# Kernel optimization log

Hardware: AMD Instinct MI355X
Metric: run time of the kernel (lower is better)

The kernel has to match this reference:

```python
"""One layer of a conditioned hybrid decoder trunk (post-norm, DeepNorm residual scaling).

Layer = [half-step SwiGLU FFN] -> [parallel token mixing: multi-scale causal pooling branch ||
sliding-window GQA-with-sinks branch, merged by per-channel sigmoid gates] -> [half-step SwiGLU FFN].
Each sub-layer: u = x * (1 + scale_c) + shift_c ; x <- LayerNorm(alpha * x + w * (1 + gate_c) * f(u)),
with w = 1/2 for the two macaron FFNs and w = 1 for the token-mixing sub-layer.

Inputs:  x (BATCH, SEQ, D_MODEL) float32, c (BATCH, D_MODEL) float32, per-layer weights stacked on a
leading DEPTH axis.  Output: (BATCH, SEQ, D_MODEL).
"""
import jax, jax.numpy as jnp
from jax import lax
import numpy as np

D_MODEL = 2048
BATCH = 4
SEQ = 4096
DEPTH = 1

N_Q_HEADS = 16
N_KV_HEADS = 4
HEAD_DIM = 64
Q_GROUP = N_Q_HEADS // N_KV_HEADS
ATTN_WIDTH = N_Q_HEADS * HEAD_DIM
KV_WIDTH = N_KV_HEADS * HEAD_DIM
WINDOW = 128
BLOCK = 128
ROPE_THETA = 500000.0
ROT_DIM = HEAD_DIM // 4
POOL_WINDOWS = (2, 4, 8, 16)
N_POOL_GROUPS = len(POOL_WINDOWS)
POOL_WIDTH = D_MODEL // 2
POOL_GROUP = POOL_WIDTH // N_POOL_GROUPS
N_BRANCHES = 2
IN_SPLITS = (POOL_WIDTH, ATTN_WIDTH, KV_WIDTH, KV_WIDTH, D_MODEL, D_MODEL)
IN_WIDTH = sum(IN_SPLITS)
D_FF = 5504
N_SUBLAYERS = 3
LN_EPS = 1e-5
DN_ALPHA = (2 * DEPTH) ** 0.25
DN_BETA = (8 * DEPTH) ** -0.25


def layer_norm(x, g, b):
    xf = x.astype(jnp.float32)
    mu = jnp.mean(xf, axis=-1, keepdims=True)
    var = jnp.mean(jnp.square(xf - mu), axis=-1, keepdims=True)
    y = (xf - mu) * lax.rsqrt(var + LN_EPS)
    return (y * g.astype(jnp.float32) + b.astype(jnp.float32)).astype(x.dtype)


def modulate(x, shift, scale):
    return x * (1.0 + scale[:, None, :]) + shift[:, None, :]


def swiglu(u, w_gu, w_down):
    a, b = jnp.split(u @ w_gu, 2, axis=-1)
    return (jax.nn.silu(a) * b) @ w_down


def rope_partial(t, cos, sin):
    half = ROT_DIM // 2
    t1 = t[..., :half]
    t2 = t[..., half:ROT_DIM]
    c = cos[None, :, None, :].astype(t.dtype)
    s = sin[None, :, None, :].astype(t.dtype)
    return jnp.concatenate([t1 * c - t2 * s, t2 * c + t1 * s, t[..., ROT_DIM:]], axis=-1)


def pool_mixer(xp, w_pool, pool_scale):
    B, S, _ = xp.shape
    groups = xp.reshape(B, S, N_POOL_GROUPS, POOL_GROUP)
    t1 = jnp.arange(S) + 1
    outs = []
    for gi, w in enumerate(POOL_WINDOWS):
        xg = groups[:, :, gi, :].astype(jnp.float32)
        cs = jnp.cumsum(xg, axis=1)
        lag = jnp.pad(cs, ((0, 0), (w, 0), (0, 0)))[:, :S]
        count = jnp.minimum(t1, w).astype(jnp.float32)[None, :, None]
        outs.append((cs - lag) / count - xg)
    pooled = jnp.stack(outs, axis=2).astype(xp.dtype)
    mixed = jnp.einsum('bsgc,gcd->bsgd', pooled, w_pool)
    return mixed.reshape(B, S, POOL_WIDTH) * pool_scale


def sliding_window_attention(q, k, v, sinks):
    B, S = q.shape[0], q.shape[1]
    nb = S // BLOCK
    qb = q.reshape(B, nb, BLOCK, N_KV_HEADS, Q_GROUP, HEAD_DIM)

    def with_prev(t):
        tb = t.reshape(B, nb, BLOCK, N_KV_HEADS, HEAD_DIM)
        prev = jnp.pad(tb[:, :-1], ((0, 0), (1, 0), (0, 0), (0, 0), (0, 0)))
        return jnp.concatenate([prev, tb], axis=2)

    kw = with_prev(k)
    vw = with_prev(v)
    s = jnp.einsum('bnqhgd,bnkhd->bnhgqk', qb, kw,
                   preferred_element_type=jnp.float32) * (HEAD_DIM ** -0.5)
    qi = jnp.arange(BLOCK)[:, None]
    kj = jnp.arange(2 * BLOCK)[None, :]
    diff = qi - kj + BLOCK
    kpos = jnp.arange(nb)[:, None, None] * BLOCK - BLOCK + kj[None]
    valid = (diff >= 0)[None] & (diff < WINDOW)[None] & (kpos >= 0)
    s = jnp.where(valid[None, :, None, None], s, -1e30)
    sink = sinks.astype(jnp.float32).reshape(1, 1, N_KV_HEADS, Q_GROUP, 1, 1)
    m = jnp.maximum(jnp.max(s, axis=-1, keepdims=True), sink)
    p = jnp.exp(s - m)
    probs = p / (jnp.sum(p, axis=-1, keepdims=True) + jnp.exp(sink - m))
    o = jnp.einsum('bnhgqk,bnkhd->bnqhgd', probs.astype(v.dtype), vw)
    return o.reshape(B, S, ATTN_WIDTH)


def setup_inputs(seed: int = 0) -> dict:
    key = jax.random.key(seed)
    ks = jax.random.split(key, 24)
    f32 = jnp.float32
    L, D = DEPTH, D_MODEL

    def nrm(k, shape, std):
        return jax.random.normal(k, shape, f32) * std

    x = jax.random.normal(ks[0], (BATCH, SEQ, D), f32)
    c = jax.random.normal(ks[1], (BATCH, D), f32)
    w_ada = nrm(ks[2], (L, D, N_SUBLAYERS * 3 * D), 0.2 * D ** -0.5)
    b_ada = nrm(ks[3], (L, N_SUBLAYERS * 3 * D), 0.01)
    ln_g = 1.0 + nrm(ks[4], (L, N_SUBLAYERS, D), 0.05)
    ln_b = nrm(ks[5], (L, N_SUBLAYERS, D), 0.01)
    w_ffn1_in = nrm(ks[6], (L, D, 2 * D_FF), DN_BETA * D ** -0.5)
    w_ffn1_out = nrm(ks[7], (L, D_FF, D), DN_BETA * D_FF ** -0.5)
    w_in = jnp.concatenate([
        nrm(ks[8], (L, D, POOL_WIDTH), D ** -0.5),
        nrm(ks[9], (L, D, ATTN_WIDTH), D ** -0.5),
        nrm(ks[10], (L, D, KV_WIDTH), D ** -0.5),
        nrm(ks[11], (L, D, KV_WIDTH), DN_BETA * D ** -0.5),
        nrm(ks[12], (L, D, N_BRANCHES * D), D ** -0.5),
    ], axis=-1)
    b_in = nrm(ks[13], (L, IN_WIDTH), 0.01)
    w_pool = nrm(ks[14], (L, N_POOL_GROUPS, POOL_GROUP, POOL_GROUP), POOL_GROUP ** -0.5)
    pool_scale = 1.0 + nrm(ks[15], (L, POOL_WIDTH), 0.1)
    sinks = nrm(ks[16], (L, N_Q_HEADS), 0.5)
    w_branch_a = nrm(ks[17], (L, POOL_WIDTH, D), DN_BETA * POOL_WIDTH ** -0.5)
    w_branch_b = nrm(ks[18], (L, ATTN_WIDTH, D), DN_BETA * ATTN_WIDTH ** -0.5)
    w_out = nrm(ks[19], (L, D, D), DN_BETA * D ** -0.5)
    w_ffn2_in = nrm(ks[20], (L, D, 2 * D_FF), DN_BETA * D ** -0.5)
    w_ffn2_out = nrm(ks[21], (L, D_FF, D), DN_BETA * D_FF ** -0.5)
    return {"x": x, "c": c, "w_ada": w_ada, "b_ada": b_ada, "ln_g": ln_g, "ln_b": ln_b,
            "w_ffn1_in": w_ffn1_in, "w_ffn1_out": w_ffn1_out, "w_in": w_in, "b_in": b_in,
            "w_pool": w_pool, "pool_scale": pool_scale, "sinks": sinks,
            "w_branch_a": w_branch_a, "w_branch_b": w_branch_b, "w_out": w_out,
            "w_ffn2_in": w_ffn2_in, "w_ffn2_out": w_ffn2_out}


def reference(x, c, w_ada, b_ada, ln_g, ln_b, w_ffn1_in, w_ffn1_out, w_in, b_in, w_pool,
              pool_scale, sinks, w_branch_a, w_branch_b, w_out, w_ffn2_in, w_ffn2_out):
    B, S, D = x.shape
    pos = jnp.arange(S, dtype=jnp.float32)
    inv_freq = ROPE_THETA ** (-jnp.arange(0, ROT_DIM, 2, dtype=jnp.float32) / ROT_DIM)
    ang = pos[:, None] * inv_freq[None, :]
    cos, sin = jnp.cos(ang), jnp.sin(ang)
    split_at = list(np.cumsum(IN_SPLITS)[:-1])
    c_act = jax.nn.silu(c)

    for l in range(DEPTH):
        mod = (c_act @ w_ada[l] + b_ada[l]).reshape(B, N_SUBLAYERS, 3, D)

        u = modulate(x, mod[:, 0, 0], mod[:, 0, 1])
        y = swiglu(u, w_ffn1_in[l], w_ffn1_out[l])
        x = layer_norm(DN_ALPHA * x + 0.5 * (1.0 + mod[:, 0, 2])[:, None, :] * y,
                       ln_g[l, 0], ln_b[l, 0])

        u = modulate(x, mod[:, 1, 0], mod[:, 1, 1])
        h = u @ w_in[l] + b_in[l]
        xp, q, k, v, gl_a, gl_b = jnp.split(h, split_at, axis=-1)
        q = rope_partial(q.reshape(B, S, N_Q_HEADS, HEAD_DIM), cos, sin)
        k = rope_partial(k.reshape(B, S, N_KV_HEADS, HEAD_DIM), cos, sin)
        v = v.reshape(B, S, N_KV_HEADS, HEAD_DIM)
        y_a = pool_mixer(xp, w_pool[l], pool_scale[l]) @ w_branch_a[l]
        y_b = sliding_window_attention(q, k, v, sinks[l]) @ w_branch_b[l]
        merged = jax.nn.sigmoid(gl_a) * y_a + jax.nn.sigmoid(gl_b) * y_b
        y = merged @ w_out[l]
        x = layer_norm(DN_ALPHA * x + (1.0 + mod[:, 1, 2])[:, None, :] * y,
                       ln_g[l, 1], ln_b[l, 1])

        u = modulate(x, mod[:, 2, 0], mod[:, 2, 1])
        y = swiglu(u, w_ffn2_in[l], w_ffn2_out[l])
        x = layer_norm(DN_ALPHA * x + 0.5 * (1.0 + mod[:, 2, 2])[:, None, :] * y,
                       ln_g[l, 2], ln_b[l, 2])
    return x
```

## Files before the change

### kernel.hip

```cpp
#include <hip/hip_runtime.h>
#include <hip/hip_cooperative_groups.h>
#include <cstdio>
#include <cstdint>
#include <cmath>
namespace cg = cooperative_groups;
#ifndef MK_ONE_LAUNCH
#define MK_ONE_LAUNCH 1
#endif
namespace pg8 {
#define PG8_LAS __attribute__((address_space(3)))
typedef unsigned short bf16_t;
typedef short bf16x8 __attribute__((ext_vector_type(8)));
typedef float f32x4 __attribute__((ext_vector_type(4)));
typedef unsigned u32x4 __attribute__((ext_vector_type(4)));
constexpr int BM = 256, BK = 64, HALF = 128, HTB = HALF * BK * 2  , STAGE_BYTES = 8 * HTB, NXCD = 8, WGM = 8;

__host__ __device__ __forceinline__ int lds_byte(int r, int c) { const int st = (r >> 4) * 2 + (c >> 5), rr = r & 15, cc = c & 31, ob = rr * 64 + cc * 2; return st * 1024 + (ob ^ (((ob >> 9) & 1) << 5)); }
__host__ __device__ __forceinline__ void stage_rc(int b, int& R, int& C) { const int st = b / 1024, sb = b % 1024, swz = sb ^ (((sb >> 9) & 1) << 5); R = (st >> 1) * 16 + swz / 64; C = (st & 1) * 32 + (swz % 64) / 2; }
__host__ __device__ __forceinline__ int perm32(int rho) { const int n = rho >> 4, i = rho & 15; return 8 * (i >> 2) + 4 * n + (i & 3); }

struct Unit { int pm, pn; };
struct Gemm { const bf16_t* A; const bf16_t* Bt; int lda, ldb, K; size_t a_pn_bytes; };

struct StaticOrder {
    int nM, nN, nwg, G, c;
    __host__ __device__ void init(int M, int N, int G_, int c_) { nM = M / BM; nN = N / BM; nwg = nM * nN; G = G_; c = c_; }
    __host__ __device__ bool next(int i, Unit& u) const {
        const long L = (long)i * G + c; if (L >= nwg) return false;
        int wgid = (int)L; { const int q = nwg / NXCD, r = nwg % NXCD, xcd = wgid % NXCD, off = wgid / NXCD; wgid = (xcd < r ? xcd * (q + 1) : r * (q + 1) + (xcd - r) * q) + off; }
        const int nig = WGM * nN, gid = wgid / nig, fm = gid * WGM, gsz = (nM - fm) < WGM ? (nM - fm) : WGM;
        u.pm = fm + ((wgid % nig) % gsz); u.pn = (wgid % nig) / gsz; return true;
    }
    __device__ __forceinline__ void a_ready(const Unit&) const {}
    __device__ __forceinline__ void done(const Unit&) const {}
};


template <class Epi, class Sched, bool ALIGN_EPI = false, bool SP2 = false>
__device__ __forceinline__ void gemm_phase(PG8_LAS unsigned char* lds, const Gemm g, const Sched& S, const Epi& E) {
    const int tid = threadIdx.x, wid = __builtin_amdgcn_readfirstlane(tid >> 6), lane = tid & 63, wr = wid >> 2, wc = wid & 3, fr = lane & 15, fq = lane >> 4;
    const int K = g.K, nt = K / BK;
    unsigned voffA[2], voffB[2];
#pragma unroll
    for (int i = 0; i < 2; ++i) { int R, C; stage_rc(tid * 16 + i * 8192, R, C); const int Rb = Epi::PERM ? ((R & ~31) + perm32(R & 31)) : R;
        voffA[i] = (unsigned)(R * g.lda + C) * 2u; voffB[i] = (unsigned)(Rb * g.ldb + C) * 2u; }
    const size_t kstep = (size_t)(BK * 2);
    const size_t hstepA = (size_t)HALF * g.lda * 2, hstepB = (size_t)HALF * g.ldb * 2;
    const size_t tstepA = 2 * hstepA, tstepB = 2 * hstepB;
    const unsigned ldsw = (unsigned)wid * 1024u;
    const int aoff = lds_byte(wr * 64 + fr, fq * 8), boff = lds_byte(wc * 32 + fr, fq * 8);
#define PG8_SA(b, h) (((b) * 2 + (h)) * HTB)
#define PG8_SB(b, h) ((4 + (b) * 2 + (h)) * HTB)
#define PG8_STAGE(bufoff, gbase, voff) do { _Pragma("unroll") for (int _i = 0; _i < 2; ++_i) \
        __builtin_amdgcn_global_load_lds((const unsigned*)((const char*)(gbase) + (voff)[_i]), (PG8_LAS unsigned*)(lds + (bufoff) + ldsw + _i * 8192), 16, 0, 0); } while (0)
#define PG8_LDA(dst, b, h) do { _Pragma("unroll") for (int m = 0; m < 4; ++m) _Pragma("unroll") for (int k = 0; k < 2; ++k) dst[m][k] = *(const PG8_LAS bf16x8*)(lds + PG8_SA(b, h) + aoff + m * 2048 + k * 1024); } while (0)
#define PG8_LDB(dst, b, h) do { _Pragma("unroll") for (int n = 0; n < 2; ++n) _Pragma("unroll") for (int k = 0; k < 2; ++k) dst[n][k] = *(const PG8_LAS bf16x8*)(lds + PG8_SB(b, h) + boff + n * 2048 + k * 1024); } while (0)
#define PG8_MMA(ai, bj, At, Bt) do { __builtin_amdgcn_s_setprio(1); _Pragma("unroll") for (int m = 0; m < 4; ++m) _Pragma("unroll") for (int n = 0; n < 2; ++n) _Pragma("unroll") for (int k = 0; k < 2; ++k) \
        acc[ai][bj][m][n] = __builtin_amdgcn_mfma_f32_16x16x32_bf16(Bt[n][k], At[m][k], acc[ai][bj][m][n], 0, 0, 0); __builtin_amdgcn_s_setprio(0); } while (0)
#define PG8_WAIT_V(n) asm volatile("s_waitcnt vmcnt(" #n ")" ::: "memory")
#define PG8_WAIT_L(n) asm volatile("s_waitcnt lgkmcnt(" #n ")" ::: "memory")
#define PG8_BAR __builtin_amdgcn_s_barrier()
#define PG8_SCHED __builtin_amdgcn_sched_barrier(0)
    Unit cur, nxt; int ui = 0;
    if (!S.next(0, cur)) return;
    f32x4 acc[2][2][4][2];
#pragma unroll
    for (int a = 0; a < 2; ++a)
#pragma unroll
        for (int b = 0; b < 2; ++b)
#pragma unroll
            for (int m = 0; m < 4; ++m)
#pragma unroll
                for (int n = 0; n < 2; ++n) acc[a][b][m][n] = (f32x4){0.f, 0.f, 0.f, 0.f};
    bf16x8 At[4][2], B0[2][2], B1[2][2];
    const char* cA = (const char*)g.A + (size_t)cur.pm * tstepA + (size_t)cur.pn * g.a_pn_bytes; const char* cB = (const char*)g.Bt + (size_t)cur.pn * tstepB;
    S.a_ready(cur);
    if constexpr (SP2) {
        PG8_STAGE(PG8_SB(0, 0), cB, voffB); PG8_STAGE(PG8_SB(0, 1), cB + hstepB, voffB); PG8_STAGE(PG8_SA(0, 0), cA, voffA); PG8_STAGE(PG8_SA(0, 1), cA + hstepA, voffA);
        if (wr == 1) PG8_BAR;
        PG8_WAIT_V(2); PG8_BAR;
        PG8_STAGE(PG8_SB(1, 0), cB + kstep, voffB); PG8_STAGE(PG8_SA(1, 0), cA + kstep, voffA); PG8_STAGE(PG8_SB(1, 1), cB + hstepB + kstep, voffB);
        PG8_WAIT_V(6); PG8_BAR;
    } else {
        PG8_STAGE(PG8_SB(0, 0), cB, voffB); PG8_STAGE(PG8_SA(0, 0), cA, voffA); PG8_STAGE(PG8_SB(0, 1), cB + hstepB, voffB); PG8_STAGE(PG8_SA(0, 1), cA + hstepA, voffA);
        if (wr == 1) PG8_BAR;
        PG8_WAIT_V(4); PG8_BAR;
        PG8_STAGE(PG8_SB(1, 0), cB + kstep, voffB); PG8_STAGE(PG8_SA(1, 0), cA + kstep, voffA); PG8_STAGE(PG8_SB(1, 1), cB + hstepB + kstep, voffB);
        PG8_WAIT_V(6); PG8_BAR;
    }
    for (;;) {
// ... 36 lines not shown
        if constexpr (ALIGN_EPI) { if (wr == 0) PG8_BAR; }
        if constexpr (!Epi::AFTER_DRAIN) { E(acc, cur, wr, wc, fr, fq); S.done(cur); }
        if (!has_next) break;
#pragma unroll
        for (int a = 0; a < 2; ++a)
#pragma unroll
            for (int b = 0; b < 2; ++b)
#pragma unroll
                for (int m = 0; m < 4; ++m)
#pragma unroll
                    for (int n = 0; n < 2; ++n) acc[a][b][m][n] = (f32x4){0.f, 0.f, 0.f, 0.f};
        cur = nxt; cA = nA; cB = nB; ++ui;
        if constexpr (ALIGN_EPI) { if (wr == 1) PG8_BAR; }
    }
    PG8_WAIT_V(0);
    if constexpr (!ALIGN_EPI) { if (wr == 0) PG8_BAR; }
    PG8_BAR;
    if constexpr (Epi::AFTER_DRAIN) { E.fused(acc, cur, wr, wc, fr, fq, lds, wid, lane); S.done(cur); }
#undef PG8_SA
#undef PG8_SB
#undef PG8_STAGE
#undef PG8_LDA
#undef PG8_LDB
#undef PG8_MMA
#undef PG8_WAIT_V
#undef PG8_WAIT_L
#undef PG8_BAR
#undef PG8_SCHED
}
}

namespace mk {
using pg8::bf16_t; using pg8::f32x4; using pg8::u32x4; using pg8::bf16x8; using pg8::Unit;
#define LAS __attribute__((address_space(3)))
typedef float f32x16 __attribute__((ext_vector_type(16)));
typedef short s16x4 __attribute__((ext_vector_type(4)));
typedef unsigned u32x2 __attribute__((ext_vector_type(2)));
typedef __bf16 bf16x2_t __attribute__((ext_vector_type(2)));
typedef float f32x2_t __attribute__((ext_vector_type(2)));

constexpr int D = 2048, BATCH = 4, SEQ = 4096, M = BATCH * SEQ, DFF = 5504, NGU = 2 * DFF, INW = 6656, PW = 1024, AW = 1024, KVW = 256, NMOD = 9 * D;
constexpr float ALPHA = 1.189207115002721f;
constexpr float LN_EPS = 1e-5f, LOG2E = 1.4426950408889634f;
constexpr int NWAVES = 8, NTHREADS = 512;
constexpr int LDS_BYTES = 147456;

constexpr size_t MiB = 1u << 20;
constexpr size_t WS_MOD = 0;
constexpr size_t WS_BAR = 384 * 1024, WS_BAR_BYTES = 16384;
constexpr size_t WS_ROPE = 512 * 1024;
constexpr size_t WS_WGU1 = 2 * MiB;
constexpr size_t WS_WD1 = WS_WGU1 + 43 * MiB;
constexpr size_t WS_WGU2 = WS_WD1 + 22 * MiB;
constexpr size_t WS_WD2 = WS_WGU2 + 43 * MiB;
constexpr size_t WS_WIN = WS_WD2 + 22 * MiB;
constexpr size_t WS_WP = WS_WIN + 26 * MiB;
constexpr size_t WS_WA = WS_WP + 1 * MiB;
constexpr size_t WS_WB = WS_WA + 4 * MiB;
constexpr size_t WS_WO = WS_WB + 4 * MiB;
constexpr size_t WS_U = WS_WO + 8 * MiB;
constexpr size_t WS_BIG = WS_U + 64 * MiB;
constexpr size_t WS_XP = WS_BIG, WS_Q = WS_XP + 32 * MiB, WS_K = WS_Q + 32 * MiB, WS_V = WS_K + 8 * MiB, WS_POOLED = WS_V + 8 * MiB, WS_MIXED = WS_POOLED + 32 * MiB, WS_O = WS_MIXED + 32 * MiB;
constexpr size_t WS_SGA = WS_BIG + 176 * MiB;
constexpr size_t WS_SGB = WS_SGA + 64 * MiB;
constexpr size_t WS_END = WS_SGB + 64 * MiB;
static_assert(WS_O + 32 * MiB <= WS_SGA && (size_t)M * DFF * 2 <= 176 * MiB && (size_t)D * DFF * 2 <= 22 * MiB, "ws map");

__device__ __forceinline__ unsigned pk_bf16(float lo, float hi) { f32x2_t v = {lo, hi}; bf16x2_t b = __builtin_convertvector(v, bf16x2_t); return __builtin_bit_cast(unsigned, b); }
__device__ __forceinline__ float bf_lo(unsigned w) { return __builtin_bit_cast(float, w << 16); }
__device__ __forceinline__ float bf_hi(unsigned w) { return __builtin_bit_cast(float, w & 0xffff0000u); }
__device__ __forceinline__ float sigmoid_f(float a) { return __builtin_amdgcn_rcpf(1.0f + __builtin_amdgcn_exp2f(-LOG2E * a)); }
__device__ __forceinline__ float silu_f(float a) { return a * sigmoid_f(a); }
__device__ __forceinline__ u32x4 pk8(const f32x4 v0, const f32x4 v1) { u32x4 w; w.x = pk_bf16(v0[0], v0[1]); w.y = pk_bf16(v0[2], v0[3]); w.z = pk_bf16(v1[0], v1[1]); w.w = pk_bf16(v1[2], v1[3]); return w; }

struct EpiSwiglu {
    static constexpr bool PERM = true, AFTER_DRAIN = false;
    bf16_t* H;
    __device__ __forceinline__ void operator()(const f32x4 (&acc)[2][2][4][2], const Unit& u, int wr, int wc, int fr, int fq) const {
        const int row0 = u.pm * 256 + wr * 64 + fr, col0 = u.pn * 128 + wc * 32 + 8 * fq;
#pragma unroll
        for (int ai = 0; ai < 2; ++ai)
#pragma unroll
            for (int m = 0; m < 4; ++m) { bf16_t* rowp = H + (size_t)(row0 + ai * 128 + m * 16) * DFF + col0;
                f32x4 h0, h1;
#pragma unroll
                for (int e = 0; e < 4; ++e) { h0[e] = silu_f(acc[ai][0][m][0][e]) * acc[ai][1][m][0][e]; h1[e] = silu_f(acc[ai][0][m][1][e]) * acc[ai][1][m][1][e]; }
                *(u32x4*)rowp = pk8(h0, h1); }
    }
};
struct EpiResid {
    static constexpr bool PERM = false, AFTER_DRAIN = false;
    const float* xin; float* zout; const float* gate; float w;
    __device__ __forceinline__ void operator()(const f32x4 (&acc)[2][2][4][2], const Unit& u, int wr, int wc, int fr, int fq) const {
        const int row0 = u.pm * 256 + wr * 64 + fr, col0 = u.pn * 256 + wc * 32 + 4 * fq;
        const float* gp = gate + (size_t)(u.pm >> 4) * NMOD + col0;
        f32x4 gv[2][2];
#pragma unroll
        for (int bj = 0; bj < 2; ++bj)
#pragma unroll
            for (int n = 0; n < 2; ++n) gv[bj][n] = (*(const f32x4*)(gp + bj * 128 + n * 16) + 1.0f) * w;
#pragma unroll
        for (int ai = 0; ai < 2; ++ai)
#pragma unroll
            for (int m = 0; m < 4; ++m) { const size_t off = (size_t)(row0 + ai * 128 + m * 16) * D + col0;
#pragma unroll
                for (int bj = 0; bj < 2; ++bj)
#pragma unroll
                    for (int n = 0; n < 2; ++n) { const f32x4 xv = *(const f32x4*)(xin + off + bj * 128 + n * 16);
                        *(f32x4*)(zout + off + bj * 128 + n * 16) = xv * ALPHA + gv[bj][n] * acc[ai][bj][m][n]; }
                asm volatile("" ::: "memory"); }
    }
};
struct EpiInProj {
    static constexpr bool PERM = true, AFTER_DRAIN = false;
    const float* bias; const float* rope; bf16_t *XP, *Q, *Kb, *Vb, *SGA, *SGB;
    __device__ __forceinline__ void operator()(const f32x4 (&acc)[2][2][4][2], const Unit& u, int wr, int wc, int fr, int fq) const {
        const int pn = u.pn; bf16_t* base; int ld, colt, mode; float sc = 1.f;
        if (pn < 4) { base = XP; ld = PW; colt = pn * 256; mode = 0; }
        else if (pn < 8) { base = Q; ld = AW; colt = (pn - 4) * 256; mode = 1; sc = 0.125f; }
        else if (pn == 8) { base = Kb; ld = KVW; colt = 0; mode = 1; }
        else if (pn == 9) { base = Vb; ld = KVW; colt = 0; mode = 0; }
        else if (pn < 18) { base = SGA; ld = D; colt = (pn - 10) * 256; mode = 2; }
        else { base = SGB; ld = D; colt = (pn - 18) * 256; mode = 2; }
        const int row0 = u.pm * 256 + wr * 64 + fr, col0 = colt + wc * 32 + 8 * fq, bcol0 = pn * 256 + wc * 32 + 8 * fq;
        f32x4 bv[2][2];
#pragma unroll
        for (int bj = 0; bj < 2; ++bj)
#pragma unroll
            for (int n = 0; n < 2; ++n) bv[bj][n] = *(const f32x4*)(bias + bcol0 + bj * 128 + 4 * n);
        const bool dorope = (mode == 1) && ((wc & 1) == 0);
        const float sg = (fq == 0) ? -1.f : 1.f;
#pragma unroll
        for (int ai = 0; ai < 2; ++ai)
#pragma unroll
            for (int m = 0; m < 4; ++m) { const int row = row0 + ai * 128 + m * 16;
                f32x4 c0 = {1.f, 1.f, 1.f, 1.f}, c1 = c0, s0 = {0.f, 0.f, 0.f, 0.f}, s1 = s0;
                if (dorope && fq < 2) { const float* rp = rope + (size_t)(row & (SEQ - 1)) * 16; c0 = *(const f32x4*)rp; c1 = *(const f32x4*)(rp + 4); s0 = *(const f32x4*)(rp + 8) * sg; s1 = *(const f32x4*)(rp + 12) * sg; }
#pragma unroll
                for (int bj = 0; bj < 2; ++bj) { f32x4 v0 = acc[ai][bj][m][0] + bv[bj][0], v1 = acc[ai][bj][m][1] + bv[bj][1];
                    if (dorope) { f32x4 p0, p1;
#pragma unroll
                        for (int e = 0; e < 4; ++e) { p0[e] = __shfl_xor(v0[e], 16); p1[e] = __shfl_xor(v1[e], 16); }
                        v0 = v0 * c0 + p0 * s0; v1 = v1 * c1 + p1 * s1; }
                    if (mode == 2) {
#pragma unroll
                        for (int e = 0; e < 4; ++e) { v0[e] = sigmoid_f(v0[e]); v1[e] = sigmoid_f(v1[e]); } }
                    v0 = v0 * sc; v1 = v1 * sc;
                    *(u32x4*)(base + (size_t)row * ld + col0 + bj * 128) = pk8(v0, v1); } }
    }
};
struct EpiPool {
    static constexpr bool PERM = true, AFTER_DRAIN = false;
    bf16_t* O; const float* scale;
    __device__ __forceinline__ void operator()(const f32x4 (&acc)[2][2][4][2], const Unit& u, int wr, int wc, int fr, int fq) const {
        const int row0 = u.pm * 256 + wr * 64 + fr, col0 = u.pn * 256 + wc * 32 + 8 * fq;
        f32x4 sv[2][2];
#pragma unroll
        for (int bj = 0; bj < 2; ++bj)
#pragma unroll
            for (int n = 0; n < 2; ++n) sv[bj][n] = *(const f32x4*)(scale + col0 + bj * 128 + 4 * n);
#pragma unroll
        for (int ai = 0; ai < 2; ++ai)
#pragma unroll
            for (int m = 0; m < 4; ++m) { bf16_t* rowp = O + (size_t)(row0 + ai * 128 + m * 16) * PW + col0;
#pragma unroll
                for (int bj = 0; bj < 2; ++bj) *(u32x4*)(rowp + bj * 128) = pk8(acc[ai][bj][m][0] * sv[bj][0], acc[ai][bj][m][1] * sv[bj][1]); }
    }
};
template <int MODE> struct EpiGate {
// ... 72 lines not shown
                for (int i = 0; i < 16; ++i) { const float p = __builtin_amdgcn_exp2f(S[t][i] * LOG2E - mxl); S[t][i] = p; sum += p; }
            sum += __shfl_xor(sum, 32); sum += __builtin_amdgcn_exp2f(sink * LOG2E - mxl);
            const float inv = 1.0f / sum;
            f32x16 o0, o1;
#pragma unroll
            for (int i = 0; i < 16; ++i) { o0[i] = 0.f; o1[i] = 0.f; }
#pragma unroll
            for (int t = 0; t < 5; ++t)
#pragma unroll
                for (int s2 = 0; s2 < 2; ++s2) {
                    u32x4 pw; pw.x = pk_bf16(S[t][8 * s2 + 0], S[t][8 * s2 + 1]); pw.y = pk_bf16(S[t][8 * s2 + 2], S[t][8 * s2 + 3]); pw.z = pk_bf16(S[t][8 * s2 + 4], S[t][8 * s2 + 5]); pw.w = pk_bf16(S[t][8 * s2 + 6], S[t][8 * s2 + 7]);
                    const bf16x8 pf = __builtin_bit_cast(bf16x8, pw);
                    const LAS bf16_t* vp = Vt + r * VT_PITCH + 32 * (rg + t) + 16 * s2 + 4 * h;
                    const s16x4 a0 = *(const LAS s16x4*)vp, a1 = *(const LAS s16x4*)(vp + 8), b0 = *(const LAS s16x4*)(vp + 32 * VT_PITCH), b1 = *(const LAS s16x4*)(vp + 32 * VT_PITCH + 8);
                    o0 = MFMA32(__builtin_shufflevector(a0, a1, 0, 1, 2, 3, 4, 5, 6, 7), pf, o0);
                    o1 = MFMA32(__builtin_shufflevector(b0, b1, 0, 1, 2, 3, 4, 5, 6, 7), pf, o1);
                    __builtin_amdgcn_sched_barrier(0);
                }
            bf16_t* op = O + tok * AW + qh * 64 + 4 * h;
#pragma unroll
            for (int g = 0; g < 4; ++g) {
                u32x2 w0, w1; w0.x = pk_bf16(o0[4 * g] * inv, o0[4 * g + 1] * inv); w0.y = pk_bf16(o0[4 * g + 2] * inv, o0[4 * g + 3] * inv);
                w1.x = pk_bf16(o1[4 * g] * inv, o1[4 * g + 1] * inv); w1.y = pk_bf16(o1[4 * g + 2] * inv, o1[4 * g + 3] * inv);
                *(u32x2*)(op + 8 * g) = w0; *(u32x2*)(op + 32 + 8 * g) = w1; }
        }
        __syncthreads();
    }
}

__device__ __forceinline__ void pool_phase(const bf16_t* XP, bf16_t* P, int gw, int NGW, int lane) {
    for (int it = gw; it < 2 * M; it += NGW) {
        const int row = it >> 1, c0 = (it & 1) * 512 + lane * 8, g = c0 >> 8, w = 2 << g, pos = row & (SEQ - 1);
        const int cnt = (pos + 1 < w) ? pos + 1 : w;
        const bf16_t* src = XP + (size_t)row * PW + c0;
        float a[8];
#pragma unroll
        for (int e = 0; e < 8; ++e) a[e] = 0.f;
        const u32x4 x0 = *(const u32x4*)src;
        for (int j = 1; j < cnt; ++j) { const u32x4 v = *(const u32x4*)(src - (size_t)j * PW);
            a[0] += bf_lo(v.x); a[1] += bf_hi(v.x); a[2] += bf_lo(v.y); a[3] += bf_hi(v.y); a[4] += bf_lo(v.z); a[5] += bf_hi(v.z); a[6] += bf_lo(v.w); a[7] += bf_hi(v.w); }
        const float xs[8] = {bf_lo(x0.x), bf_hi(x0.x), bf_lo(x0.y), bf_hi(x0.y), bf_lo(x0.z), bf_hi(x0.z), bf_lo(x0.w), bf_hi(x0.w)};
        const float ic = 1.0f / (float)cnt; float o[8];
#pragma unroll
        for (int e = 0; e < 8; ++e) o[e] = (a[e] + xs[e]) * ic - xs[e];
        u32x4 ow; ow.x = pk_bf16(o[0], o[1]); ow.y = pk_bf16(o[2], o[3]); ow.z = pk_bf16(o[4], o[5]); ow.w = pk_bf16(o[6], o[7]);
        *(u32x4*)(P + (size_t)row * PW + c0) = ow;
    }
}

__device__ __forceinline__ float wave_sum(float v) {
#pragma unroll
    for (int o = 1; o < 64; o <<= 1) v += __shfl_xor(v, o);
    return v;
}
template <int MODE> __device__ __forceinline__ void row_phase(const float* xin, float* xout, bf16_t* U, const float* lng, const float* lnb, const float* shift, const float* scale, int gw, int NGW, int lane) {
    for (int row = gw; row < M; row += NGW) {
        const f32x4* xr = (const f32x4*)(xin + (size_t)row * D) + lane;
        f32x4 v[8];
#pragma unroll
        for (int j = 0; j < 8; ++j) v[j] = xr[64 * j];
        if (MODE != 0) {
            float s = 0.f;
#pragma unroll
            for (int j = 0; j < 8; ++j) s += (v[j][0] + v[j][1]) + (v[j][2] + v[j][3]);
            const float mean = wave_sum(s) * (1.0f / D); float s2 = 0.f;
#pragma unroll
            for (int j = 0; j < 8; ++j) { v[j] = v[j] - mean; s2 += (v[j][0] * v[j][0] + v[j][1] * v[j][1]) + (v[j][2] * v[j][2] + v[j][3] * v[j][3]); }
            const float rstd = 1.0f / sqrtf(wave_sum(s2) * (1.0f / D) + LN_EPS);
            f32x4* xo = (f32x4*)(xout + (size_t)row * D) + lane;
#pragma unroll
            for (int j = 0; j < 8; ++j) { const f32x4 gg = *((const f32x4*)lng + lane + 64 * j), bb = *((const f32x4*)lnb + lane + 64 * j); v[j] = v[j] * rstd * gg + bb; xo[64 * j] = v[j]; }
        }
        if (MODE != 2) {
            const int b = row >> 12;
            const f32x4* sh = (const f32x4*)(shift + (size_t)b * NMOD) + lane; const f32x4* sc = (const f32x4*)(scale + (size_t)b * NMOD) + lane;
            u32x2* uo = (u32x2*)(U + (size_t)row * D) + lane;
#pragma unroll
            for (int j = 0; j < 8; ++j) { const f32x4 t = v[j] * (sc[64 * j] + 1.0f) + sh[64 * j]; u32x2 w; w.x = pk_bf16(t[0], t[1]); w.y = pk_bf16(t[2], t[3]); uo[64 * j] = w; }
        }
    }
}

__device__ __forceinline__ void transpose_item(const float* W, int K, int N, bf16_t* WT, int k0, int n0, int drow0, LAS float* scr, int lane) {
#pragma unroll 8
    for (int i = 0; i < 32; ++i) { const int kk = 2 * i + (lane >> 5); scr[kk * 33 + (lane & 31)] = W[(size_t)(k0 + kk) * N + n0 + (lane & 31)]; }
    asm volatile("s_waitcnt lgkmcnt(0)" ::: "memory");
    const int c = lane & 7;
#pragma unroll
    for (int j = 0; j < 4; ++j) { const int n = (lane >> 3) + 8 * j; const LAS float* s = scr + (8 * c) * 33 + n;
        u32x4 o; o.x = pk_bf16(s[0 * 33], s[1 * 33]); o.y = pk_bf16(s[2 * 33], s[3 * 33]); o.z = pk_bf16(s[4 * 33], s[5 * 33]); o.w = pk_bf16(s[6 * 33], s[7 * 33]);
        *(u32x4*)(WT + (size_t)(drow0 + n) * K + k0 + 8 * c) = o; }
    asm volatile("s_waitcnt lgkmcnt(0)" ::: "memory");
}
__device__ __forceinline__ void transpose_plain(const float* W, int K, int N, bf16_t* WT, int item, LAS float* scr, int lane) {
    const int nblk = N / 32, kb = item / nblk, nb = item % nblk; transpose_item(W, K, N, WT, 64 * kb, 32 * nb, 32 * nb, scr, lane);
}
__device__ __forceinline__ void transpose_gu(const float* W, bf16_t* WT, int item, LAS float* scr, int lane) {
    const int nblk = NGU / 32, kb = item / nblk, nb = item % nblk, n0 = 32 * nb, bj = n0 / DFF, rem = n0 - bj * DFF, pn = rem >> 7, i0 = rem & 127;
    transpose_item(W, D, NGU, WT, 64 * kb, n0, 256 * pn + 128 * bj + i0, scr, lane);
}

#define RLX_AGENT __ATOMIC_RELAXED, __HIP_MEMORY_SCOPE_AGENT
#define XB_TMO      128
#define XB_XCNT(j)  (256  + 64 * (j))
#define XB_XSUB(j)  (1280 + 64 * (j))
#define XB_XGEN(j)  (2304 + 64 * (j))
#define XB_TOP      3328
#define XB_TOPGEN   3392
#define XCD_BAR_WORDS 3456
#define XB_SPIN_CAP (1u << 18)

__device__ __forceinline__ unsigned xb_ld(unsigned* p)              { return __hip_atomic_load(p, __ATOMIC_RELAXED, __HIP_MEMORY_SCOPE_AGENT); }
__device__ __forceinline__ unsigned xb_add(unsigned* p, unsigned v) { return __hip_atomic_fetch_add(p, v, __ATOMIC_RELAXED, __HIP_MEMORY_SCOPE_AGENT); }
__device__ __forceinline__ unsigned xb_xcc_id() { return (unsigned)__builtin_amdgcn_s_getreg((3 << 11) | 20) & 0xFu; }
#define XB_SPIN(cond, bar) do { unsigned _sp = 0; while (cond) { __builtin_amdgcn_s_sleep(1); \
    if ((++_sp & 255u) == 0u) { if (xb_ld(&(bar)[XB_TMO])) break; if (_sp > XB_SPIN_CAP) { atomicAdd(&(bar)[XB_TMO], 1u); break; } } } } while (0)

struct XcdBarrier {
    unsigned* bar; unsigned x;
    volatile LAS unsigned* st;
};

__device__ __forceinline__ XcdBarrier xcd_barrier_post(unsigned* bar, volatile LAS unsigned* st) {
    XcdBarrier b; b.bar = bar; b.x = xb_xcc_id(); b.st = st;
    if (threadIdx.x == 0) (void)xb_add(&bar[XB_XCNT(b.x)], 1u);
    return b;
}
__device__ __forceinline__ void xcd_barrier_complete(unsigned* bar, unsigned x, unsigned& nloc, unsigned& nx) {
    const unsigned G = gridDim.x * gridDim.y * gridDim.z;
    unsigned sum, cnt, mine, sp = 0u;
    for (;;) {
        sum = 0u; cnt = 0u; mine = 0u;
#pragma unroll
        for (unsigned j = 0; j < 16; ++j) { const unsigned c = xb_ld(&bar[XB_XCNT(j)]); sum += c; cnt += (c > 0u) ? 1u : 0u; mine = (j == x) ? c : mine; }
        if (sum == G) break;
        __builtin_amdgcn_s_sleep(1);
        if ((++sp & 255u) == 0u) { if (xb_ld(&bar[XB_TMO])) break; if (sp > XB_SPIN_CAP) { atomicAdd(&bar[XB_TMO], 1u); break; } }
    }
    nloc = mine > 0u ? mine : 1u; nx = cnt > 0u ? cnt : 1u;
}

__device__ __forceinline__ void xcd_barrier(const XcdBarrier& b) {
    asm volatile("s_waitcnt vmcnt(0)" ::: "memory");
    __syncthreads();
    if (threadIdx.x == 0) {
        unsigned* bar = b.bar;
        __builtin_amdgcn_s_waitcnt(0);
        unsigned nloc = b.st[0], nx = b.st[1];
        if (nloc == 0u) { xcd_barrier_complete(bar, b.x, nloc, nx); b.st[0] = nloc; b.st[1] = nx; }
        const unsigned old = xb_add(&bar[XB_XSUB(b.x)], 1u);
        const unsigned gen = old / nloc;
        if (old + 1u == (gen + 1u) * nloc) {
            __builtin_amdgcn_fence(__ATOMIC_RELEASE, "agent");
            asm volatile("s_waitcnt vmcnt(0)" ::: "memory");
            const unsigned og = xb_add(&bar[XB_TOP], 1u);
            const unsigned tg = og / nx;
            if (og + 1u == (tg + 1u) * nx) xb_add(&bar[XB_TOPGEN], 1u);
            else XB_SPIN(xb_ld(&bar[XB_TOPGEN]) == tg, bar);
            __builtin_amdgcn_fence(__ATOMIC_ACQUIRE, "agent");
            xb_add(&bar[XB_XGEN(b.x)], 1u);
            asm volatile("s_waitcnt vmcnt(0)" ::: "memory");
        } else {
            XB_SPIN(xb_ld(&bar[XB_XGEN(b.x)]) == gen, bar);
            __builtin_amdgcn_fence(__ATOMIC_ACQUIRE, "agent");
            asm volatile("s_waitcnt vmcnt(0)" ::: "memory");
        }
    }
    __syncthreads();
}

struct Args { const float* in[18]; float* out; unsigned char* ws; float inv_freq[8]; int ph_lo, ph_hi; };
constexpr int N_PHASES = 14;

__global__ void __launch_bounds__(NTHREADS, 2) fwd_kernel(Args args) {
    extern __shared__ __attribute__((aligned(16))) unsigned char lds_raw[];
    LAS unsigned char* lds = (LAS unsigned char*)lds_raw;
    const int tid = threadIdx.x, lane = tid & 63, wave = __builtin_amdgcn_readfirstlane(tid >> 6);
    const int G = gridDim.x, bid = blockIdx.x;
    const int gw = bid * NWAVES + wave, NGW = G * NWAVES;
#define x (args.in[0])
#define c (args.in[1])
#define w_ada (args.in[2])
#define b_ada (args.in[3])
#define ln_g (args.in[4])
#define ln_b (args.in[5])
#define w_ffn1_in (args.in[6])
#define w_ffn1_out (args.in[7])
#define w_in (args.in[8])
#define b_in (args.in[9])
#define w_pool (args.in[10])
#define pool_scale (args.in[11])
#define sinks (args.in[12])
#define w_branch_a (args.in[13])
#define w_branch_b (args.in[14])
#define w_out (args.in[15])
#define w_ffn2_in (args.in[16])
#define w_ffn2_out (args.in[17])
#define out (args.out)
#define WSP(T, off) ((T*)(args.ws + (off)))
#define MOD WSP(float, WS_MOD)
#define ROPE WSP(float, WS_ROPE)
#define WGU1 WSP(bf16_t, WS_WGU1)
#define WD1 WSP(bf16_t, WS_WD1)
#define WGU2 WSP(bf16_t, WS_WGU2)
#define WD2 WSP(bf16_t, WS_WD2)
#define WIN WSP(bf16_t, WS_WIN)
#define WP WSP(bf16_t, WS_WP)
#define WA WSP(bf16_t, WS_WA)
#define WB WSP(bf16_t, WS_WB)
#define WO WSP(bf16_t, WS_WO)
#define U WSP(bf16_t, WS_U)
#define MERGED WSP(bf16_t, WS_U)
#define H WSP(bf16_t, WS_BIG)
#define XP WSP(bf16_t, WS_XP)
#define Q WSP(bf16_t, WS_Q)
#define KB WSP(bf16_t, WS_K)
#define VB WSP(bf16_t, WS_V)
#define POOLED WSP(bf16_t, WS_POOLED)
#define MIXED WSP(bf16_t, WS_MIXED)
#define OB WSP(bf16_t, WS_O)
#define SGA WSP(bf16_t, WS_SGA)
#define SGB WSP(bf16_t, WS_SGB)
    const int lo = args.ph_lo, hi = args.ph_hi;
#if MK_ONE_LAUNCH
    volatile LAS unsigned* MISC = (volatile LAS unsigned*)(lds + 131072 + 320);
    if (tid < 32) MISC[tid] = 0u;
    __syncthreads();
    XcdBarrier bar = xcd_barrier_post((unsigned*)(args.ws + WS_BAR), MISC + 8);
    if (hi > 1000) cg::this_grid().sync();
#endif
#ifndef MK_PHASES
#define MK_PHASES 0x3fff
#endif
#define IN(k) (((MK_PHASES >> (k)) & 1) && lo <= (k) && (k) < hi)
#if MK_ONE_LAUNCH
#define SEAM(k) do { if (IN(k) && IN((k) + 1)) xcd_barrier(bar); } while (0)
#else
#define SEAM(k) do { } while (0)
#endif
#define GEMM(EPI, g, S, E) pg8::gemm_phase<EPI, pg8::StaticOrder, true, true>(lds, g, S, E)

    if (IN(0)) {
        LAS float* cact = (LAS float*)lds;
        LAS float* red = (LAS float*)(lds + 32768);
        for (int i = tid; i < BATCH * D; i += NTHREADS) cact[i] = silu_f(c[i]);
        __syncthreads();
        for (int item = bid; item < 256; item += G) {
            const int col0 = item * 72, rsub = lane / 18, cl = lane - rsub * 18;
            f32x4 a0 = {0.f, 0.f, 0.f, 0.f}, a1 = a0, a2 = a0, a3 = a0;
            if (lane < 54) {
                const float* wp = w_ada + col0 + 4 * cl;
#pragma unroll 8
                for (int k = wave * 256 + rsub; k < wave * 256 + 256; k += 3) { const f32x4 wv = *(const f32x4*)(wp + (size_t)k * NMOD);
                    a0 += wv * cact[k]; a1 += wv * cact[D + k]; a2 += wv * cact[2 * D + k]; a3 += wv * cact[3 * D + k]; }
                LAS float* rp = red + ((wave * 3 + rsub) * 4) * 72 + 4 * cl;
                *(LAS f32x4*)(rp) = a0; *(LAS f32x4*)(rp + 72) = a1; *(LAS f32x4*)(rp + 144) = a2; *(LAS f32x4*)(rp + 216) = a3;
            }
            __syncthreads();
            if (tid < 288) { const int b = tid / 72, cc = tid - b * 72; float s = b_ada[col0 + cc];
                for (int p = 0; p < 24; ++p) s += red[(p * 4 + b) * 72 + cc];
                MOD[(size_t)b * NMOD + col0 + cc] = s; }
            __syncthreads();
        }
        for (int i = bid * NTHREADS + tid; i < SEQ * 8; i += G * NTHREADS) { const int pos = i >> 3, j = i & 7; const float ang = (float)pos * args.inv_freq[j];
            ROPE[pos * 16 + j] = cosf(ang); ROPE[pos * 16 + 8 + j] = sinf(ang); }
        __syncthreads();
        LAS float* scr = (LAS float*)(lds + wave * 16384);
        constexpr int I_GU = (D / 64) * (NGU / 32), I_DN = (DFF / 64) * (D / 32), I_IN = (D / 64) * (INW / 32), I_P = 4 * 8, I_BR = (1024 / 64) * (D / 32), I_O = (D / 64) * (D / 32);
        constexpr int NITEMS = 2 * I_GU + 2 * I_DN + I_IN + 4 * I_P + 2 * I_BR + I_O;
        for (int it = gw; it < NITEMS; it += NGW) {
            int r = it;
            if (r < I_GU) { transpose_gu(w_ffn1_in, WGU1, r, scr, lane); continue; } r -= I_GU;
            if (r < I_DN) { transpose_plain(w_ffn1_out, DFF, D, WD1, r, scr, lane); continue; } r -= I_DN;
            if (r < I_IN) { transpose_plain(w_in, D, INW, WIN, r, scr, lane); continue; } r -= I_IN;
            if (r < 4 * I_P) { const int g = r / I_P; transpose_plain(w_pool + (size_t)g * 65536, 256, 256, WP + (size_t)g * 65536, r - g * I_P, scr, lane); continue; } r -= 4 * I_P;
            if (r < I_BR) { transpose_plain(w_branch_a, 1024, D, WA, r, scr, lane); continue; } r -= I_BR;
            if (r < I_BR) { transpose_plain(w_branch_b, 1024, D, WB, r, scr, lane); continue; } r -= I_BR;
            if (r < I_O) { transpose_plain(w_out, D, D, WO, r, scr, lane); continue; } r -= I_O;
            if (r < I_GU) { transpose_gu(w_ffn2_in, WGU2, r, scr, lane); continue; } r -= I_GU;
            transpose_plain(w_ffn2_out, DFF, D, WD2, r, scr, lane);
        }
        __syncthreads();
    }
    SEAM(0);
    if (IN(1)) row_phase<0>(x, nullptr, U, nullptr, nullptr, MOD + 0 * D, MOD + 1 * D, gw, NGW, lane);
    SEAM(1);
    if (IN(2)) { pg8::Gemm g{U, WGU1, D, D, D, 0}; pg8::StaticOrder S; S.init(M, NGU, G, bid); EpiSwiglu E{H}; GEMM(EpiSwiglu, g, S, E); }
    SEAM(2);
    if (IN(3)) { pg8::Gemm g{H, WD1, DFF, DFF, DFF, 0}; pg8::StaticOrder S; S.init(M, D, G, bid); EpiResid E{x, out, MOD + 2 * D, 0.5f}; GEMM(EpiResid, g, S, E); }
    SEAM(3);
    if (IN(4)) row_phase<1>(out, out, U, ln_g, ln_b, MOD + 3 * D, MOD + 4 * D, gw, NGW, lane);
    SEAM(4);
    if (IN(5)) { pg8::Gemm g{U, WIN, D, D, D, 0}; pg8::StaticOrder S; S.init(M, INW, G, bid); EpiInProj E{b_in, ROPE, XP, Q, KB, VB, SGA, SGB}; GEMM(EpiInProj, g, S, E); }
    SEAM(5);
    if (IN(6)) { attn_phase(lds, Q, KB, VB, OB, sinks, G, bid); pool_phase(XP, POOLED, gw, NGW, lane); }
    SEAM(6);
    if (IN(7)) { int kp = 256; asm volatile("" : "+s"(kp)); pg8::Gemm g{POOLED, WP, PW, 256, kp, 512}; pg8::StaticOrder S; S.init(M, PW, G, bid); EpiPool E{MIXED, pool_scale}; GEMM(EpiPool, g, S, E); }
    SEAM(7);
    if (IN(8)) {
        { pg8::Gemm g{MIXED, WA, PW, PW, PW, 0}; pg8::StaticOrder S; S.init(M, D, G, bid); EpiGate<0> E{SGA, nullptr, nullptr}; GEMM(EpiGate<0>, g, S, E); }
        { pg8::Gemm g{OB, WB, AW, AW, AW, 0}; pg8::StaticOrder S; S.init(M, D, G, bid); EpiGate<1> E{SGB, SGA, MERGED}; GEMM(EpiGate<1>, g, S, E); }
    }
    SEAM(8);
    if (IN(9)) { pg8::Gemm g{MERGED, WO, D, D, D, 0}; pg8::StaticOrder S; S.init(M, D, G, bid); EpiResid E{out, out, MOD + 5 * D, 1.0f}; GEMM(EpiResid, g, S, E); }
    SEAM(9);
    if (IN(10)) row_phase<1>(out, out, U, ln_g + D, ln_b + D, MOD + 6 * D, MOD + 7 * D, gw, NGW, lane);
    SEAM(10);
    if (IN(11)) { pg8::Gemm g{U, WGU2, D, D, D, 0}; pg8::StaticOrder S; S.init(M, NGU, G, bid); EpiSwiglu E{H}; GEMM(EpiSwiglu, g, S, E); }
    SEAM(11);
    if (IN(12)) { pg8::Gemm g{H, WD2, DFF, DFF, DFF, 0}; pg8::StaticOrder S; S.init(M, D, G, bid); EpiResid E{out, out, MOD + 8 * D, 0.5f}; GEMM(EpiResid, g, S, E); }
    SEAM(12);
    if (IN(13)) row_phase<2>(out, out, nullptr, ln_g + 2 * D, ln_b + 2 * D, nullptr, nullptr, gw, NGW, lane);
#undef IN
#undef SEAM
#undef GEMM
#undef x
#undef c
#undef w_ada
#undef b_ada
#undef ln_g
#undef ln_b
#undef w_ffn1_in
#undef w_ffn1_out
#undef w_in
#undef b_in
#undef w_pool
#undef pool_scale
#undef sinks
#undef w_branch_a
#undef w_branch_b
#undef w_out
#undef w_ffn2_in
#undef w_ffn2_out
#undef out
#undef WSP
#undef MOD
#undef ROPE
#undef WGU1
#undef WD1
#undef WGU2
#undef WD2
#undef WIN
#undef WP
#undef WA
#undef WB
#undef WO
#undef U
#undef MERGED
#undef H
#undef XP
#undef Q
#undef KB
#undef VB
#undef POOLED
#undef MIXED
#undef OB
#undef SGA
#undef SGB
}
}

extern "C" void kernel_launch(void* const* d_in, const int* in_sizes, int n_in, void* d_out, int out_size, void* d_ws, size_t ws_size, hipStream_t stream) {
    using namespace mk;
    static int grid = 0;
    if (grid == 0) {
        if (n_in != 18 || in_sizes[0] != M * D || out_size != M * D || ws_size < WS_END) { fprintf(stderr, "kernel_launch: unexpected shapes (n_in %d, in0 %d, out %d, ws %zu < %zu)\n", n_in, n_in > 0 ? in_sizes[0] : -1, out_size, ws_size, (size_t)WS_END); grid = -1; return; }
        int dev = 0, cus = 0, per_cu = 0;
        if (hipGetDevice(&dev) != hipSuccess || hipDeviceGetAttribute(&cus, hipDeviceAttributeMultiprocessorCount, dev) != hipSuccess) { grid = -1; return; }
        if (hipFuncSetAttribute((const void*)fwd_kernel, hipFuncAttributeMaxDynamicSharedMemorySize, LDS_BYTES) != hipSuccess) { fprintf(stderr, "kernel_launch: hipFuncSetAttribute failed\n"); grid = -1; return; }
        if (hipOccupancyMaxActiveBlocksPerMultiprocessor(&per_cu, (const void*)fwd_kernel, NTHREADS, LDS_BYTES) != hipSuccess || per_cu < 1) { fprintf(stderr, "kernel_launch: occupancy query says %d\n", per_cu); per_cu = 1; }
        (void)hipGetLastError();
        grid = cus * per_cu;
    }
    if (grid < 0) return;
    Args a{};
    for (int i = 0; i < 18; ++i) a.in[i] = (const float*)d_in[i];
    a.out = (float*)d_out; a.ws = (unsigned char*)d_ws;
    for (int j = 0; j < 8; ++j) a.inv_freq[j] = (float)pow(500000.0, -(double)j / 8.0);
#if MK_ONE_LAUNCH
    a.ph_lo = 0; a.ph_hi = N_PHASES;
    if (hipMemsetAsync((char*)d_ws + WS_BAR, 0, WS_BAR_BYTES, stream) != hipSuccess) { fprintf(stderr, "kernel_launch: memset of the barrier words failed\n"); return; }
    void* kargs[] = {&a};
    hipError_t e = hipLaunchCooperativeKernel((const void*)fwd_kernel, dim3(grid), dim3(NTHREADS), kargs, LDS_BYTES, stream);
    if (e != hipSuccess) fprintf(stderr, "kernel_launch: cooperative launch failed: %s (grid %d)\n", hipGetErrorString(e), grid);
#else
    for (int p = 0; p < N_PHASES; ++p) { a.ph_lo = p; a.ph_hi = p + 1; hipLaunchKernelGGL(fwd_kernel, dim3(grid), dim3(NTHREADS), LDS_BYTES, stream, a); }
#endif
}
```

Before: 3.022 ms.

## Defer late weight transposes into idle GEMM tail blocks and vectorise SwiGLU epilogue

The up-front weight-transpose phase now converts only the weights needed early. The ffn1 down-projection transpose moves into the tail of the ffn1 gate/up GEMM phase, and the ffn2 weight transposes move into the tail of the in-projection GEMM phase. In both cases the work runs on blocks that have no GEMM tile in the last round. The transpose loads are batched into registers before the LDS stores, and the SwiGLU epilogue computes exp2/rcp in vector form. A debug repeat mask for the multi-launch path is also added. The risk is load imbalance if the idle-block share is small, plus higher register pressure from the 32-float staging buffer.

```diff
diff --git a/kernel.hip b/kernel.hip
--- a/kernel.hip
+++ b/kernel.hip
@@ -6,6 +6,9 @@
 namespace cg = cooperative_groups;
 #ifndef MK_ONE_LAUNCH
 #define MK_ONE_LAUNCH 1
+#endif
+#ifndef MK_REPEAT_MASK
+#define MK_REPEAT_MASK 0
 #endif
 namespace pg8 {
 #define PG8_LAS __attribute__((address_space(3)))
@@ -208,9 +211,14 @@
         for (int ai = 0; ai < 2; ++ai)
 #pragma unroll
             for (int m = 0; m < 4; ++m) { bf16_t* rowp = H + (size_t)(row0 + ai * 128 + m * 16) * DFF + col0;
-                f32x4 h0, h1;
-#pragma unroll
-                for (int e = 0; e < 4; ++e) { h0[e] = silu_f(acc[ai][0][m][0][e]) * acc[ai][1][m][0][e]; h1[e] = silu_f(acc[ai][0][m][1][e]) * acc[ai][1][m][1][e]; }
+                const f32x4 a0 = acc[ai][0][m][0], a1 = acc[ai][0][m][1];
+                f32x4 e0 = a0 * (-LOG2E), e1 = a1 * (-LOG2E);
+#pragma unroll
+                for (int e = 0; e < 4; ++e) { e0[e] = __builtin_amdgcn_exp2f(e0[e]); e1[e] = __builtin_amdgcn_exp2f(e1[e]); }
+                e0 = e0 + 1.0f; e1 = e1 + 1.0f;
+#pragma unroll
+                for (int e = 0; e < 4; ++e) { e0[e] = __builtin_amdgcn_rcpf(e0[e]); e1[e] = __builtin_amdgcn_rcpf(e1[e]); }
+                const f32x4 h0 = (a0 * acc[ai][1][m][0]) * e0, h1 = (a1 * acc[ai][1][m][1]) * e1;
                 *(u32x4*)rowp = pk8(h0, h1); }
     }
 };
@@ -449,8 +457,12 @@
 }
 
 __device__ __forceinline__ void transpose_item(const float* W, int K, int N, bf16_t* WT, int k0, int n0, int drow0, LAS float* scr, int lane) {
-#pragma unroll 8
-    for (int i = 0; i < 32; ++i) { const int kk = 2 * i + (lane >> 5); scr[kk * 33 + (lane & 31)] = W[(size_t)(k0 + kk) * N + n0 + (lane & 31)]; }
+    float tv[32];
+    const float* wp = W + (size_t)(k0 + (lane >> 5)) * N + n0 + (lane & 31);
+#pragma unroll
+    for (int i = 0; i < 32; ++i) tv[i] = wp[(size_t)(2 * i) * N];
+#pragma unroll
+    for (int i = 0; i < 32; ++i) scr[(2 * i + (lane >> 5)) * 33 + (lane & 31)] = tv[i];
     asm volatile("s_waitcnt lgkmcnt(0)" ::: "memory");
     const int c = lane & 7;
 #pragma unroll
@@ -536,6 +548,12 @@
     __syncthreads();
 }
 
+__device__ __forceinline__ bool idle_share(int nunits, int G, int bid, int wave, int& w0, int& nw) {
+    const int maxU = (nunits + G - 1) / G, first_idle = nunits - (maxU - 1) * G;
+    if (first_idle >= G) { w0 = bid * NWAVES + wave; nw = G * NWAVES; return true; }
+    if (bid < first_idle) return false;
+    w0 = (bid - first_idle) * NWAVES + wave; nw = (G - first_idle) * NWAVES; return true;
+}
 struct Args { const float* in[18]; float* out; unsigned char* ws; float inv_freq[8]; int ph_lo, ph_hi; };
 constexpr int N_PHASES = 14;
 
@@ -633,32 +651,34 @@
             ROPE[pos * 16 + j] = cosf(ang); ROPE[pos * 16 + 8 + j] = sinf(ang); }
         __syncthreads();
         LAS float* scr = (LAS float*)(lds + wave * 16384);
-        constexpr int I_GU = (D / 64) * (NGU / 32), I_DN = (DFF / 64) * (D / 32), I_IN = (D / 64) * (INW / 32), I_P = 4 * 8, I_BR = (1024 / 64) * (D / 32), I_O = (D / 64) * (D / 32);
-        constexpr int NITEMS = 2 * I_GU + 2 * I_DN + I_IN + 4 * I_P + 2 * I_BR + I_O;
+        constexpr int I_GU = (D / 64) * (NGU / 32), I_IN = (D / 64) * (INW / 32), I_P = 4 * 8, I_BR = (1024 / 64) * (D / 32), I_O = (D / 64) * (D / 32);
+        constexpr int NITEMS = I_GU + I_IN + 4 * I_P + 2 * I_BR + I_O;
         for (int it = gw; it < NITEMS; it += NGW) {
             int r = it;
             if (r < I_GU) { transpose_gu(w_ffn1_in, WGU1, r, scr, lane); continue; } r -= I_GU;
-            if (r < I_DN) { transpose_plain(w_ffn1_out, DFF, D, WD1, r, scr, lane); continue; } r -= I_DN;
             if (r < I_IN) { transpose_plain(w_in, D, INW, WIN, r, scr, lane); continue; } r -= I_IN;
             if (r < 4 * I_P) { const int g = r / I_P; transpose_plain(w_pool + (size_t)g * 65536, 256, 256, WP + (size_t)g * 65536, r - g * I_P, scr, lane); continue; } r -= 4 * I_P;
             if (r < I_BR) { transpose_plain(w_branch_a, 1024, D, WA, r, scr, lane); continue; } r -= I_BR;
             if (r < I_BR) { transpose_plain(w_branch_b, 1024, D, WB, r, scr, lane); continue; } r -= I_BR;
-            if (r < I_O) { transpose_plain(w_out, D, D, WO, r, scr, lane); continue; } r -= I_O;
-            if (r < I_GU) { transpose_gu(w_ffn2_in, WGU2, r, scr, lane); continue; } r -= I_GU;
-            transpose_plain(w_ffn2_out, DFF, D, WD2, r, scr, lane);
+            transpose_plain(w_out, D, D, WO, r, scr, lane);
         }
         __syncthreads();
     }
     SEAM(0);
     if (IN(1)) row_phase<0>(x, nullptr, U, nullptr, nullptr, MOD + 0 * D, MOD + 1 * D, gw, NGW, lane);
     SEAM(1);
-    if (IN(2)) { pg8::Gemm g{U, WGU1, D, D, D, 0}; pg8::StaticOrder S; S.init(M, NGU, G, bid); EpiSwiglu E{H}; GEMM(EpiSwiglu, g, S, E); }
+    if (IN(2)) { { pg8::Gemm g{U, WGU1, D, D, D, 0}; pg8::StaticOrder S; S.init(M, NGU, G, bid); EpiSwiglu E{H}; GEMM(EpiSwiglu, g, S, E); }
+        int w0, nw; if (idle_share((M / 256) * (NGU / 256), G, bid, wave, w0, nw)) { LAS float* scr = (LAS float*)(lds + wave * 16384);
+            for (int it = w0; it < (DFF / 64) * (D / 32); it += nw) transpose_plain(w_ffn1_out, DFF, D, WD1, it, scr, lane); } }
     SEAM(2);
     if (IN(3)) { pg8::Gemm g{H, WD1, DFF, DFF, DFF, 0}; pg8::StaticOrder S; S.init(M, D, G, bid); EpiResid E{x, out, MOD + 2 * D, 0.5f}; GEMM(EpiResid, g, S, E); }
     SEAM(3);
     if (IN(4)) row_phase<1>(out, out, U, ln_g, ln_b, MOD + 3 * D, MOD + 4 * D, gw, NGW, lane);
     SEAM(4);
-    if (IN(5)) { pg8::Gemm g{U, WIN, D, D, D, 0}; pg8::StaticOrder S; S.init(M, INW, G, bid); EpiInProj E{b_in, ROPE, XP, Q, KB, VB, SGA, SGB}; GEMM(EpiInProj, g, S, E); }
+    if (IN(5)) { { pg8::Gemm g{U, WIN, D, D, D, 0}; pg8::StaticOrder S; S.init(M, INW, G, bid); EpiInProj E{b_in, ROPE, XP, Q, KB, VB, SGA, SGB}; GEMM(EpiInProj, g, S, E); }
+        int w0, nw; if (idle_share((M / 256) * (INW / 256), G, bid, wave, w0, nw)) { LAS float* scr = (LAS float*)(lds + wave * 16384);
+            constexpr int I_GU = (D / 64) * (NGU / 32), I_DN = (DFF / 64) * (D / 32);
+            for (int it = w0; it < I_GU + I_DN; it += nw) { if (it < I_GU) transpose_gu(w_ffn2_in, WGU2, it, scr, lane); else transpose_plain(w_ffn2_out, DFF, D, WD2, it - I_GU, scr, lane); } } }
     SEAM(5);
     if (IN(6)) { attn_phase(lds, Q, KB, VB, OB, sinks, G, bid); pool_phase(XP, POOLED, gw, NGW, lane); }
     SEAM(6);
@@ -751,6 +771,6 @@
     hipError_t e = hipLaunchCooperativeKernel((const void*)fwd_kernel, dim3(grid), dim3(NTHREADS), kargs, LDS_BYTES, stream);
     if (e != hipSuccess) fprintf(stderr, "kernel_launch: cooperative launch failed: %s (grid %d)\n", hipGetErrorString(e), grid);
 #else
-    for (int p = 0; p < N_PHASES; ++p) { a.ph_lo = p; a.ph_hi = p + 1; hipLaunchKernelGGL(fwd_kernel, dim3(grid), dim3(NTHREADS), LDS_BYTES, stream, a); }
+    for (int p = 0; p < N_PHASES; ++p) for (int rep = 0; rep < ((MK_REPEAT_MASK >> p) & 1) + 1; ++rep) { a.ph_lo = p; a.ph_hi = p + 1; hipLaunchKernelGGL(fwd_kernel, dim3(grid), dim3(NTHREADS), LDS_BYTES, stream, a); }
 #endif
 }
```

Result: no change. 2.971 ms (-1.7%).
